# Optimization experiments

Hardware: AMD Instinct MI355X
Metric: run time of the kernel (lower is better)

The kernel has to match this reference:

```python
"""Hybrid decoder layer: sandwich-normalised parallel token mixers (Griffin RG-LRU branch + sliding-window GQA with attention sinks) merged by per-channel sigmoid gates, followed by a sandwich-normalised squared-ReLU MLP.

Inputs:  x (BATCH, SEQ, D_MODEL) float32, positions (BATCH, SEQ) int32, per-layer weights stacked on a leading DEPTH axis.
Output:  (BATCH, SEQ, D_MODEL).
"""
import jax, jax.numpy as jnp
from jax import lax
import numpy as np

D_MODEL = 2048
BATCH = 4
SEQ = 8192
DEPTH = 1

D_RNN = 2048
N_RNN_BLOCKS = 8
RNN_BLOCK = D_RNN // N_RNN_BLOCKS
CONV_WIDTH = 4
LRU_C = 8.0
N_Q_HEADS = 32
N_KV_HEADS = 4
HEAD_DIM = 64
Q_GROUP = N_Q_HEADS // N_KV_HEADS
WINDOW = 128
ATTN_BLOCK = 128
ROPE_THETA = 10000.0
D_FF = 4 * D_MODEL
RMS_EPS = 1e-6
NEG_INF = -1e30

IN_SPLITS = (D_RNN, D_RNN, N_Q_HEADS * HEAD_DIM, N_KV_HEADS * HEAD_DIM, N_KV_HEADS * HEAD_DIM, D_MODEL, D_MODEL)
IN_OFFSETS = tuple(int(o) for o in np.cumsum(IN_SPLITS)[:-1])
D_IN = int(sum(IN_SPLITS))


def rmsnorm(x, g):
    xf = x.astype(jnp.float32)
    y = xf * lax.rsqrt(jnp.mean(xf * xf, axis=-1, keepdims=True) + RMS_EPS)
    return (y * g.astype(jnp.float32)).astype(x.dtype)


def rope(x, positions):
    half = HEAD_DIM // 2
    inv_freq = ROPE_THETA ** (-jnp.arange(0, HEAD_DIM, 2, dtype=jnp.float32) / HEAD_DIM)
    ang = positions.astype(jnp.float32)[..., None] * inv_freq
    cos = jnp.cos(ang)[:, :, None, :]
    sin = jnp.sin(ang)[:, :, None, :]
    xf = x.astype(jnp.float32)
    x1, x2 = xf[..., :half], xf[..., half:]
    out = jnp.concatenate([x1 * cos - x2 * sin, x2 * cos + x1 * sin], axis=-1)
    return out.astype(x.dtype)


def causal_depthwise_conv(x, w, b):
    S = x.shape[1]
    xp = jnp.pad(x, ((0, 0), (CONV_WIDTH - 1, 0), (0, 0)))
    y = b
    for k in range(CONV_WIDTH):
        y = y + xp[:, k:k + S] * w[k]
    return y


def rg_lru(x, positions, w_a, b_a, w_x, b_x, lam):
    B, S, _ = x.shape
    xf = x.astype(jnp.float32)
    xb = xf.reshape(B, S, N_RNN_BLOCKS, RNN_BLOCK)
    r = jax.nn.sigmoid(jnp.einsum('bsni,nij->bsnj', xb, w_a.astype(jnp.float32)).reshape(B, S, D_RNN) + b_a)
    i = jax.nn.sigmoid(jnp.einsum('bsni,nij->bsnj', xb, w_x.astype(jnp.float32)).reshape(B, S, D_RNN) + b_x)
    log_a = -LRU_C * r * jax.nn.softplus(-lam.astype(jnp.float32))
    a = jnp.exp(log_a)
    mult = jnp.sqrt(-jnp.expm1(2.0 * log_a))
    reset = (positions == 0)[..., None]
    a = jnp.where(reset, 0.0, a)
    mult = jnp.where(reset, 1.0, mult)
    b = mult * (i * xf)

    def combine(left, right):
        a_l, b_l = left
        a_r, b_r = right
        return a_l * a_r, a_r * b_l + b_r

    _, h = lax.associative_scan(combine, (a, b), axis=1)
    return h.astype(x.dtype)


def sliding_window_sink_attention(q, k, v, sinks):
    B, S = q.shape[0], q.shape[1]
    T = ATTN_BLOCK
    NB = S // T
    scale = HEAD_DIM ** -0.5
    qb = q.reshape(B, NB, T, N_KV_HEADS, Q_GROUP, HEAD_DIM) * scale
    kb = k.reshape(B, NB, T, N_KV_HEADS, HEAD_DIM)
    vb = v.reshape(B, NB, T, N_KV_HEADS, HEAD_DIM)
    pad = ((0, 0), (1, 0), (0, 0), (0, 0), (0, 0))
    kk = jnp.concatenate([jnp.pad(kb, pad)[:, :-1], kb], axis=2)
    vv = jnp.concatenate([jnp.pad(vb, pad)[:, :-1], vb], axis=2)
    scores = jnp.einsum('bnqhgd,bnkhd->bnhgqk', qb, kk).astype(jnp.float32)
    qi = jnp.arange(T)[:, None]
    ki = jnp.arange(2 * T)[None, :]
    dist = qi + T - ki
    band = (dist >= 0) & (dist < WINDOW)
    not_pad = (jnp.arange(NB)[:, None, None] > 0) | (ki >= T)[None]
    valid = (band[None] & not_pad)[None, :, None, None]
    scores = jnp.where(valid, scores, NEG_INF)
    sink = sinks.astype(jnp.float32).reshape(N_KV_HEADS, Q_GROUP)[None, None, :, :, None, None]
    m = jnp.maximum(jnp.max(scores, axis=-1, keepdims=True), sink)
    p = jnp.exp(scores - m)
    denom = jnp.sum(p, axis=-1, keepdims=True) + jnp.exp(sink - m)
    probs = (p / denom).astype(v.dtype)
    out = jnp.einsum('bnhgqk,bnkhd->bnqhgd', probs, vv)
    return out.reshape(B, S, N_Q_HEADS * HEAD_DIM)


def setup_inputs(seed: int = 0) -> dict:
    key = jax.random.key(seed)
    ks = jax.random.split(key, 20)
    f32 = jnp.float32
    L = DEPTH

    def nrm(k, shape, scale):
        return jax.random.normal(k, shape, f32) * scale

    def gain(k):
        return 1.0 + 0.05 * jax.random.normal(k, (L, D_MODEL), f32)

    x = jax.random.normal(ks[0], (BATCH, SEQ, D_MODEL), f32)
    positions = jnp.broadcast_to(jnp.arange(SEQ, dtype=jnp.int32)[None, :], (BATCH, SEQ))
    u = jax.random.uniform(ks[9], (L, D_RNN), f32, 0.9, 0.999)
    a0 = u ** (1.0 / LRU_C)
    lru_lambda = jnp.log(a0) - jnp.log1p(-a0)
    return {
        "x": x,
        "positions": positions,
        "norm_mix_pre": gain(ks[1]),
        "w_in": nrm(ks[2], (L, D_MODEL, D_IN), D_MODEL ** -0.5),
        "conv_w": nrm(ks[3], (L, CONV_WIDTH, D_RNN), CONV_WIDTH ** -0.5),
        "conv_b": nrm(ks[4], (L, D_RNN), 0.01),
        "w_rg_a": nrm(ks[5], (L, N_RNN_BLOCKS, RNN_BLOCK, RNN_BLOCK), RNN_BLOCK ** -0.5),
        "b_rg_a": nrm(ks[6], (L, D_RNN), 0.01),
        "w_rg_x": nrm(ks[7], (L, N_RNN_BLOCKS, RNN_BLOCK, RNN_BLOCK), RNN_BLOCK ** -0.5),
        "b_rg_x": nrm(ks[8], (L, D_RNN), 0.01),
        "lru_lambda": lru_lambda,
        "attn_sinks": nrm(ks[10], (L, N_Q_HEADS), 0.5),
        "w_rnn_proj": nrm(ks[11], (L, D_RNN, D_MODEL), D_RNN ** -0.5),
        "w_attn_proj": nrm(ks[12], (L, N_Q_HEADS * HEAD_DIM, D_MODEL), (N_Q_HEADS * HEAD_DIM) ** -0.5),
        "w_out": nrm(ks[13], (L, D_MODEL, D_MODEL), D_MODEL ** -0.5),
        "norm_mix_post": gain(ks[14]),
        "norm_mlp_pre": gain(ks[15]),
        "w_mlp_up": nrm(ks[16], (L, D_MODEL, D_FF), D_MODEL ** -0.5),
        "w_mlp_down": nrm(ks[17], (L, D_FF, D_MODEL), D_FF ** -0.5),
        "norm_mlp_post": gain(ks[18]),
    }


def reference(x, positions, norm_mix_pre, w_in, conv_w, conv_b, w_rg_a, b_rg_a, w_rg_x, b_rg_x, lru_lambda, attn_sinks, w_rnn_proj, w_attn_proj, w_out, norm_mix_post, norm_mlp_pre, w_mlp_up, w_mlp_down, norm_mlp_post):
    B, S, _ = x.shape
    for l in range(DEPTH):
        h = rmsnorm(x, norm_mix_pre[l])
        proj = h @ w_in[l]
        xr, yr, q, k, v, g_rnn, g_attn = jnp.split(proj, IN_OFFSETS, axis=-1)
        xr = causal_depthwise_conv(xr, conv_w[l], conv_b[l])
        xr = rg_lru(xr, positions, w_rg_a[l], b_rg_a[l], w_rg_x[l], b_rg_x[l], lru_lambda[l])
        y_rnn = xr * jax.nn.gelu(yr)
        q = rope(q.reshape(B, S, N_Q_HEADS, HEAD_DIM), positions)
        k = rope(k.reshape(B, S, N_KV_HEADS, HEAD_DIM), positions)
        v = v.reshape(B, S, N_KV_HEADS, HEAD_DIM)
        y_att = sliding_window_sink_attention(q, k, v, attn_sinks[l])
        mix = jax.nn.sigmoid(g_rnn) * (y_rnn @ w_rnn_proj[l]) + jax.nn.sigmoid(g_attn) * (y_att @ w_attn_proj[l])
        x = x + rmsnorm(mix @ w_out[l], norm_mix_post[l])
        h = rmsnorm(x, norm_mlp_pre[l])
        u = jnp.square(jax.nn.relu(h @ w_mlp_up[l]))
        x = x + rmsnorm(u @ w_mlp_down[l], norm_mlp_post[l])
    return x
```

## Files before the change

### kernel.hip

```cpp
#include <hip/hip_runtime.h>
#include <hip/hip_cooperative_groups.h>
#include <cstdio>
#include <cstdint>
namespace cg = cooperative_groups;

#define LAS __attribute__((address_space(3)))
typedef unsigned short bf16_t;
typedef short bf16x8 __attribute__((ext_vector_type(8)));
typedef short s16x4 __attribute__((ext_vector_type(4)));
typedef float f32x4 __attribute__((ext_vector_type(4)));
typedef float f32x2 __attribute__((ext_vector_type(2)));
typedef float f32x16 __attribute__((ext_vector_type(16)));
typedef unsigned u32x4 __attribute__((ext_vector_type(4)));
typedef unsigned u32x2 __attribute__((ext_vector_type(2)));

constexpr int D_MODEL = 2048, BATCH = 4, SEQ = 8192, M_TOK = BATCH * SEQ;
constexpr int D_RNN = 2048, D_FF = 8192, D_IN = 10752;
constexpr int OFF_XR = 0, OFF_YR = 2048, OFF_Q = 4096, OFF_K = 6144, OFF_V = 6400, OFF_GR = 6656, OFF_GA = 8704;
constexpr float RMS_EPS = 1e-6f;
constexpr float LOG2E = 1.4426950408889634f;

constexpr size_t MiB = 1u << 20;
constexpr size_t WS_COS = 0, WS_SIN = 4 * MiB, WS_SUMA = 8 * MiB, WS_SUMB = 10 * MiB, WS_HIN = 12 * MiB;
constexpr size_t WS_WRGA = 14 * MiB, WS_WRGX = 15 * MiB, WS_WIN = 16 * MiB, WS_WRNN = 58 * MiB, WS_WATT = 66 * MiB, WS_WOUT = 74 * MiB;
// ... 211 lines not shown
};

__device__ __forceinline__ void p0_transpose_item(const float* W, int K, int N, bf16_t* WT, LAS float* scr, int item, int lane, float scale = 1.0f) {
    const int nblk = N / 32, kb = item / nblk, nb = item % nblk, k0 = 64 * kb, n0 = 32 * nb;
    float tv[32];
#pragma unroll
    for (int i = 0; i < 32; ++i) tv[i] = W[(size_t)(k0 + 2 * i + (lane >> 5)) * N + n0 + (lane & 31)];
#pragma unroll
    for (int i = 0; i < 32; ++i) scr[(2 * i + (lane >> 5)) * 33 + (lane & 31)] = tv[i] * scale;
    asm volatile("s_waitcnt lgkmcnt(0)" ::: "memory");
    const int c = lane & 7;
#pragma unroll
    for (int j = 0; j < 4; ++j) { const int n = (lane >> 3) + 8 * j; const LAS float* s = scr + (8 * c) * 33 + n;
        u32x4 o; o.x = cvt_pk_bf16(s[0 * 33], s[1 * 33]); o.y = cvt_pk_bf16(s[2 * 33], s[3 * 33]); o.z = cvt_pk_bf16(s[4 * 33], s[5 * 33]); o.w = cvt_pk_bf16(s[6 * 33], s[7 * 33]);
        *(u32x4*)(WT + (size_t)(n0 + n) * K + k0 + 8 * c) = o; }
    asm volatile("s_waitcnt lgkmcnt(0)" ::: "memory");
}

__device__ __forceinline__ void rms_row_to_bf16(const float* xrow, const float* g, bf16_t* orow, int lane) {
    const f32x4* xr = (const f32x4*)xrow + lane; const f32x4* gr = (const f32x4*)g + lane;
    f32x4 v[8]; float s = 0.f;
#pragma unroll
    for (int j = 0; j < 8; ++j) { v[j] = xr[64 * j]; s += (v[j].x * v[j].x + v[j].y * v[j].y) + (v[j].z * v[j].z + v[j].w * v[j].w); }
    const float rstd = 1.0f / sqrtf(wave_sum(s) * (1.f / D_MODEL) + RMS_EPS);
    u32x2* o8 = (u32x2*)orow + lane;
#pragma unroll
    for (int j = 0; j < 8; ++j) { const f32x4 gg = gr[64 * j]; u32x2 w; w.x = cvt_pk_bf16(v[j].x * rstd * gg.x, v[j].y * rstd * gg.y); w.y = cvt_pk_bf16(v[j].z * rstd * gg.z, v[j].w * rstd * gg.w); o8[64 * j] = w; }
}

constexpr int XC_LD = 264;
constexpr int XC_BYTES = 128 * XC_LD * 2;
__device__ __forceinline__ void rnn_tile(const Args& a, LAS unsigned char* lds, int tile, int nblk) {
    int tid_ = threadIdx.x; asm volatile("" : "+v"(tid_));
    const int tid = tid_, lane = tid & 63, w = __builtin_amdgcn_readfirstlane(tid >> 6), hi = lane >> 5, l32 = lane & 31;
    bf16_t* proj = (bf16_t*)(a.ws + WS_P);
    bf16_t* qbuf = (bf16_t*)a.out;
    LAS bf16_t* xc = (LAS bf16_t*)lds;
    LAS bf16_t* yg = (LAS bf16_t*)(lds + XC_BYTES);
    LAS unsigned* rmask = (LAS unsigned*)(lds + 2 * XC_BYTES);
    const int tok0 = tile * 128, sidx0 = (tile & 63) * 128;
#pragma unroll
    for (int i = 0; i < 8; ++i) { const int p = tid + 512 * i, row = p >> 5, c16 = p & 31;
        *(LAS u32x4*)(yg + row * XC_LD + c16 * 8) = *(const u32x4*)(proj + (size_t)(tok0 + row) * D_IN + OFF_YR + nblk * 256 + c16 * 8); }
    {
        const int cgp = tid & 31, ts = tid >> 5, ch = nblk * 256 + cgp * 8;
        float wk[4][8], bb[8];
#pragma unroll
        for (int k = 0; k < 4; ++k) { const f32x4 w0 = *(const f32x4*)(a.conv_w + k * D_RNN + ch), w1 = *(const f32x4*)(a.conv_w + k * D_RNN + ch + 4);
            wk[k][0] = w0.x; wk[k][1] = w0.y; wk[k][2] = w0.z; wk[k][3] = w0.w; wk[k][4] = w1.x; wk[k][5] = w1.y; wk[k][6] = w1.z; wk[k][7] = w1.w; }
        { const f32x4 b0 = *(const f32x4*)(a.conv_b + ch), b1 = *(const f32x4*)(a.conv_b + ch + 4); bb[0] = b0.x; bb[1] = b0.y; bb[2] = b0.z; bb[3] = b0.w; bb[4] = b1.x; bb[5] = b1.y; bb[6] = b1.z; bb[7] = b1.w; }
        u32x4 raw[11];
#pragma unroll
        for (int j = 0; j < 11; ++j) { const int tl = ts * 8 + j - 3;
            if (sidx0 + tl >= 0) raw[j] = *(const u32x4*)(proj + (size_t)(tok0 + tl) * D_IN + OFF_XR + ch); else raw[j] = (u32x4){0u, 0u, 0u, 0u}; }
#pragma unroll
        for (int j = 0; j < 8; ++j) { float y[8];
#pragma unroll
            for (int e = 0; e < 8; ++e) y[e] = bb[e];
#pragma unroll
            for (int k = 0; k < 4; ++k) { const u32x4 r = raw[j + k];
                y[0] += wk[k][0] * bflo(r.x); y[1] += wk[k][1] * bfhi(r.x); y[2] += wk[k][2] * bflo(r.y); y[3] += wk[k][3] * bfhi(r.y);
                y[4] += wk[k][4] * bflo(r.z); y[5] += wk[k][5] * bfhi(r.z); y[6] += wk[k][6] * bflo(r.w); y[7] += wk[k][7] * bfhi(r.w); }
            u32x4 o; o.x = cvt_pk_bf16(y[0], y[1]); o.y = cvt_pk_bf16(y[2], y[3]); o.z = cvt_pk_bf16(y[4], y[5]); o.w = cvt_pk_bf16(y[6], y[7]);
            *(LAS u32x4*)(xc + (ts * 8 + j) * XC_LD + cgp * 8) = o; }
        if (tid < 128) { const bool z = (a.pos[tok0 + tid] == 0); const unsigned long long bal = __ballot(z); if (lane == 0) { rmask[2 * w] = (unsigned)bal; rmask[2 * w + 1] = (unsigned)(bal >> 32); } }
    }
    __syncthreads();
    const int cl = w * 32 + l32, c = nblk * 256 + cl;
    const bf16_t* wa = (const bf16_t*)(a.ws + WS_WRGA) + ((size_t)((nblk * 8 + w) * 16) * 64 + lane) * 8;
    const bf16_t* wx = (const bf16_t*)(a.ws + WS_WRGX) + ((size_t)((nblk * 8 + w) * 16) * 64 + lane) * 8;
    const float bav = -LOG2E * a.b_rg_a[c], bxv = -LOG2E * a.b_rg_x[c];
    f32x16 ga[4], gx[4];
#pragma unroll
    for (int mb = 0; mb < 4; ++mb)
#pragma unroll
        for (int i = 0; i < 16; ++i) { ga[mb][i] = bav; gx[mb][i] = bxv; }
    bf16x8 fa[4], fx[4];
#pragma unroll
    for (int p = 0; p < 3; ++p) { fa[p] = *(const bf16x8*)(wa + 512 * p); fx[p] = *(const bf16x8*)(wx + 512 * p); }
#pragma unroll
    for (int kk = 0; kk < 16; ++kk) {
        if (kk + 3 < 16) { fa[(kk + 3) & 3] = *(const bf16x8*)(wa + 512 * (kk + 3)); fx[(kk + 3) & 3] = *(const bf16x8*)(wx + 512 * (kk + 3)); }
#pragma unroll
        for (int mb = 0; mb < 4; ++mb) {
            const bf16x8 af = *(const LAS bf16x8*)(xc + (32 * mb + l32) * XC_LD + 16 * kk + 8 * hi);
            ga[mb] = __builtin_amdgcn_mfma_f32_32x32x16_bf16(af, fa[kk & 3], ga[mb], 0, 0, 0);
            gx[mb] = __builtin_amdgcn_mfma_f32_32x32x16_bf16(af, fx[kk & 3], gx[mb], 0, 0, 0);
        }
    }
    const float nsp = -8.0f * LOG2E * log1pf(expf(-a.lam[c]));
    float H = 0.f, C = 1.f;
#pragma unroll
    for (int mb = 0; mb < 4; ++mb) {
        const unsigned mw = (unsigned)__builtin_amdgcn_readfirstlane((int)rmask[mb]);
        float av[16], bv[16];
#pragma unroll
        for (int i = 0; i < 16; ++i) {
            const int row = 8 * (i >> 2) + 4 * hi + (i & 3);
            const float r = __builtin_amdgcn_rcpf(1.0f + __builtin_amdgcn_exp2f(ga[mb][i])), ig = __builtin_amdgcn_rcpf(1.0f + __builtin_amdgcn_exp2f(gx[mb][i]));
            const float aa = __builtin_amdgcn_exp2f(nsp * r);
            const float mult = __builtin_amdgcn_sqrtf(fmaf(-aa, aa, 1.0f));
            const float xv = bf2f(xc[(32 * mb + row) * XC_LD + cl]);
            av[i] = aa; bv[i] = mult * ig * xv;
        }
        if (mw != 0u) {
#pragma unroll
            for (int i = 0; i < 16; ++i) { const int row = 8 * (i >> 2) + 4 * hi + (i & 3);
                if ((mw >> row) & 1u) { const float ig = __builtin_amdgcn_rcpf(1.0f + __builtin_amdgcn_exp2f(gx[mb][i])); av[i] = 0.f; bv[i] = ig * bf2f(xc[(32 * mb + row) * XC_LD + cl]); } }
        }
#pragma unroll
        for (int g = 0; g < 4; ++g) {
            const float As = (av[4 * g] * av[4 * g + 1]) * (av[4 * g + 2] * av[4 * g + 3]);
            const float Bs = ((bv[4 * g] * av[4 * g + 1] + bv[4 * g + 1]) * av[4 * g + 2] + bv[4 * g + 2]) * av[4 * g + 3] + bv[4 * g + 3];
            const float Ao = __shfl_xor(As, 32), Bo = __shfl_xor(Bs, 32);
            const float Alo = hi ? Ao : As, Blo = hi ? Bo : Bs, Ahi = hi ? As : Ao, Bhi = hi ? Bs : Bo;
            float hs = hi ? (H * Alo + Blo) : H, cs = hi ? (C * Alo) : C;
#pragma unroll
            for (int j = 0; j < 4; ++j) { hs = av[4 * g + j] * hs + bv[4 * g + j]; cs *= av[4 * g + j];
                const int li = (32 * mb + 8 * g + 4 * hi + j) * XC_LD + cl;
                const float gy = bf2f(yg[li]);
                xc[li] = (bf16_t)(cvt_pk_bf16(hs * gy, 0.f) & 0xffffu); yg[li] = (bf16_t)(cvt_pk_bf16(cs * gy, 0.f) & 0xffffu); }
            H = (H * Alo + Blo) * Ahi + Bhi; C *= Alo * Ahi;
        }
    }
    if (hi == 0) { ((float*)(a.ws + WS_SUMA))[(size_t)tile * D_RNN + c] = C; ((float*)(a.ws + WS_SUMB))[(size_t)tile * D_RNN + c] = H; }
    __syncthreads();
#pragma unroll
    for (int i = 0; i < 8; ++i) { const int p = tid + 512 * i, row = p >> 5, c16 = p & 31;
        *(u32x4*)(proj + (size_t)(tok0 + row) * D_IN + OFF_YR + nblk * 256 + c16 * 8) = *(const LAS u32x4*)(xc + row * XC_LD + c16 * 8);
        *(u32x4*)(qbuf + (size_t)(tok0 + row) * D_RNN + nblk * 256 + c16 * 8) = *(const LAS u32x4*)(yg + row * XC_LD + c16 * 8); }
    __syncthreads();
}
__device__ __forceinline__ void rnn_fixup(const Args& a, int bx, int G) {
    bf16_t* proj = (bf16_t*)(a.ws + WS_P); const bf16_t* qbuf = (const bf16_t*)a.out; const float* hin = (const float*)(a.ws + WS_HIN);
    int tid_ = threadIdx.x; asm volatile("" : "+v"(tid_));
    for (int idx = bx * 512 + tid_; idx < M_TOK * 256; idx += G * 512) {
        const int row = idx >> 8, c8 = (idx & 255) * 8, tile = row >> 7;
        bf16_t* pp = proj + (size_t)row * D_IN + OFF_YR + c8;
        const u32x4 p = *(const u32x4*)pp, q = *(const u32x4*)(qbuf + (size_t)row * D_RNN + c8);
        const f32x4 h0 = *(const f32x4*)(hin + (size_t)tile * D_RNN + c8), h1 = *(const f32x4*)(hin + (size_t)tile * D_RNN + c8 + 4);
        u32x4 o;
        o.x = cvt_pk_bf16(bflo(p.x) + bflo(q.x) * h0.x, bfhi(p.x) + bfhi(q.x) * h0.y); o.y = cvt_pk_bf16(bflo(p.y) + bflo(q.y) * h0.z, bfhi(p.y) + bfhi(q.y) * h0.w);
        o.z = cvt_pk_bf16(bflo(p.z) + bflo(q.z) * h1.x, bfhi(p.z) + bfhi(q.z) * h1.y); o.w = cvt_pk_bf16(bflo(p.w) + bflo(q.w) * h1.z, bfhi(p.w) + bfhi(q.w) * h1.w);
        *(u32x4*)pp = o;
    }
}

constexpr int KS_LD = 72, VT_LD = 264, VT_OFF = 256 * KS_LD * 2;
constexpr int TAB_LDB = 144, TC_OFF = VT_OFF + 64 * VT_LD * 2, TS_OFF = TC_OFF + 128 * TAB_LDB, ST_OFF = TS_OFF + 128 * TAB_LDB, ST_LDB = 144, ST_WAVE = 32 * ST_LDB;
static_assert(ST_OFF + 8 * ST_WAVE <= LDS_BYTES, "attention LDS map");
__device__ __forceinline__ void attn_item(const Args& a, LAS unsigned char* lds, int item) {
    int tid_ = threadIdx.x; asm volatile("" : "+v"(tid_));
    const int tid = tid_, lane = tid & 63, w = __builtin_amdgcn_readfirstlane(tid >> 6), hi = lane >> 5, l32 = lane & 31;
    const int b = item >> 8, nb = (item >> 2) & 63, hk = item & 3;
    bf16_t* proj = (bf16_t*)(a.ws + WS_P);
    const float* tcos = (const float*)(a.ws + WS_COS); const float* tsin = (const float*)(a.ws + WS_SIN);
    LAS bf16_t* Ks = (LAS bf16_t*)lds; LAS bf16_t* Vt = (LAS bf16_t*)(lds + VT_OFF);
    const int tok0 = b * SEQ + nb * 128;
    const int hq = hk * 8 + w;
    const float sink2 = a.sinks[hq] * LOG2E;
    const float CS = 0.125f * LOG2E;
    u32x4 qraw[4];
    LAS unsigned char* stage = lds + ST_OFF + w * ST_WAVE;
    const int st_rw = ((lane >> 3) * ST_LDB) + (lane & 7) * 16;
#define ATT_LOADQ(QQ) do { const bf16_t* qp_ = proj + (size_t)(tok0 + 32 * (QQ) + (lane >> 3)) * D_IN + OFF_Q + hq * 64 + 8 * (lane & 7); \
        _Pragma("unroll") for (int it = 0; it < 4; ++it) qraw[it] = *(const u32x4*)(qp_ + (size_t)(8 * it) * D_IN); } while (0)
    ATT_LOADQ(0);
    {
        const int key = tid >> 1, part = tid & 1;
        if (nb == 0 && key < 128) {
            const u32x4 z = (u32x4){0u, 0u, 0u, 0u};
            *(LAS u32x4*)(Ks + key * KS_LD + 16 * part) = z; *(LAS u32x4*)(Ks + key * KS_LD + 16 * part + 8) = z;
            *(LAS u32x4*)(Ks + key * KS_LD + 32 + 16 * part) = z; *(LAS u32x4*)(Ks + key * KS_LD + 32 + 16 * part + 8) = z;
#pragma unroll
            for (int e = 0; e < 32; ++e) Vt[(32 * part + e) * VT_LD + key] = 0;
        } else {
            const int tok = tok0 - 128 + key;
            const bf16_t* ksrc = proj + (size_t)tok * D_IN + OFF_K + hk * 64 + 16 * part;
            const u32x4 x1a = *(const u32x4*)(ksrc), x1b = *(const u32x4*)(ksrc + 8), x2a = *(const u32x4*)(ksrc + 32), x2b = *(const u32x4*)(ksrc + 40);
            float x1[16], x2[16], cs[16], sn[16];
            x1[0] = bflo(x1a.x); x1[1] = bfhi(x1a.x); x1[2] = bflo(x1a.y); x1[3] = bfhi(x1a.y); x1[4] = bflo(x1a.z); x1[5] = bfhi(x1a.z); x1[6] = bflo(x1a.w); x1[7] = bfhi(x1a.w);
            x1[8] = bflo(x1b.x); x1[9] = bfhi(x1b.x); x1[10] = bflo(x1b.y); x1[11] = bfhi(x1b.y); x1[12] = bflo(x1b.z); x1[13] = bfhi(x1b.z); x1[14] = bflo(x1b.w); x1[15] = bfhi(x1b.w);
            x2[0] = bflo(x2a.x); x2[1] = bfhi(x2a.x); x2[2] = bflo(x2a.y); x2[3] = bfhi(x2a.y); x2[4] = bflo(x2a.z); x2[5] = bfhi(x2a.z); x2[6] = bflo(x2a.w); x2[7] = bfhi(x2a.w);
            x2[8] = bflo(x2b.x); x2[9] = bfhi(x2b.x); x2[10] = bflo(x2b.y); x2[11] = bfhi(x2b.y); x2[12] = bflo(x2b.z); x2[13] = bfhi(x2b.z); x2[14] = bflo(x2b.w); x2[15] = bfhi(x2b.w);
#pragma unroll
            for (int q4 = 0; q4 < 4; ++q4) { const f32x4 cv = *(const f32x4*)(tcos + (size_t)tok * 32 + 16 * part + 4 * q4), sv = *(const f32x4*)(tsin + (size_t)tok * 32 + 16 * part + 4 * q4);
                cs[4 * q4] = cv.x; cs[4 * q4 + 1] = cv.y; cs[4 * q4 + 2] = cv.z; cs[4 * q4 + 3] = cv.w; sn[4 * q4] = sv.x; sn[4 * q4 + 1] = sv.y; sn[4 * q4 + 2] = sv.z; sn[4 * q4 + 3] = sv.w; }
            float o1[16], o2[16];
#pragma unroll
            for (int e = 0; e < 16; ++e) { o1[e] = x1[e] * cs[e] - x2[e] * sn[e]; o2[e] = x2[e] * cs[e] + x1[e] * sn[e]; }
            u32x4 wv;
            wv.x = cvt_pk_bf16(o1[0], o1[1]); wv.y = cvt_pk_bf16(o1[2], o1[3]); wv.z = cvt_pk_bf16(o1[4], o1[5]); wv.w = cvt_pk_bf16(o1[6], o1[7]); *(LAS u32x4*)(Ks + key * KS_LD + 16 * part) = wv;
            wv.x = cvt_pk_bf16(o1[8], o1[9]); wv.y = cvt_pk_bf16(o1[10], o1[11]); wv.z = cvt_pk_bf16(o1[12], o1[13]); wv.w = cvt_pk_bf16(o1[14], o1[15]); *(LAS u32x4*)(Ks + key * KS_LD + 16 * part + 8) = wv;
            wv.x = cvt_pk_bf16(o2[0], o2[1]); wv.y = cvt_pk_bf16(o2[2], o2[3]); wv.z = cvt_pk_bf16(o2[4], o2[5]); wv.w = cvt_pk_bf16(o2[6], o2[7]); *(LAS u32x4*)(Ks + key * KS_LD + 32 + 16 * part) = wv;
            wv.x = cvt_pk_bf16(o2[8], o2[9]); wv.y = cvt_pk_bf16(o2[10], o2[11]); wv.z = cvt_pk_bf16(o2[12], o2[13]); wv.w = cvt_pk_bf16(o2[14], o2[15]); *(LAS u32x4*)(Ks + key * KS_LD + 32 + 16 * part + 8) = wv;
            const bf16_t* vsrc = proj + (size_t)tok * D_IN + OFF_V + hk * 64 + 32 * part;
#pragma unroll
            for (int q4 = 0; q4 < 4; ++q4) { const u32x4 vv = *(const u32x4*)(vsrc + 8 * q4); LAS bf16_t* vd = Vt + (32 * part + 8 * q4) * VT_LD + key;
                vd[0 * VT_LD] = (bf16_t)(vv.x & 0xffffu); vd[1 * VT_LD] = (bf16_t)(vv.x >> 16); vd[2 * VT_LD] = (bf16_t)(vv.y & 0xffffu); vd[3 * VT_LD] = (bf16_t)(vv.y >> 16);
                vd[4 * VT_LD] = (bf16_t)(vv.z & 0xffffu); vd[5 * VT_LD] = (bf16_t)(vv.z >> 16); vd[6 * VT_LD] = (bf16_t)(vv.w & 0xffffu); vd[7 * VT_LD] = (bf16_t)(vv.w >> 16); }
        }
    }
#pragma unroll
    for (int i = 0; i < 2; ++i) { const int idx = tid + 512 * i, tk = idx >> 3, f4 = idx & 7;
        *(LAS f32x4*)(lds + TC_OFF + tk * TAB_LDB + f4 * 16) = *(const f32x4*)(tcos + (size_t)tok0 * 32 + idx * 4);
        *(LAS f32x4*)(lds + TS_OFF + tk * TAB_LDB + f4 * 16) = *(const f32x4*)(tsin + (size_t)tok0 * 32 + idx * 4); }
    __syncthreads();
#pragma unroll 1
    for (int qq = 0; qq < 4; ++qq) {
        bf16_t* obase = (bf16_t*)(a.ws + WS_H) + (size_t)(tok0 + 32 * qq + (lane >> 3)) * 2048 + hq * 64 + 8 * (lane & 7);
        bf16x8 qf[4];
#pragma unroll
        for (int it = 0; it < 4; ++it) *(LAS u32x4*)(stage + st_rw + it * 8 * ST_LDB) = qraw[it];
        u32x4 qfr[4]; f32x4 qc[4], qs[4];
#pragma unroll
        for (int dd = 0; dd < 4; ++dd) qfr[dd] = *(const LAS u32x4*)(stage + l32 * ST_LDB + (16 * dd + 8 * hi) * 2);
#pragma unroll
        for (int d2 = 0; d2 < 2; ++d2) { const int to = (32 * qq + l32) * TAB_LDB + (16 * d2 + 8 * hi) * 4;
            qc[2 * d2] = *(const LAS f32x4*)(lds + TC_OFF + to); qc[2 * d2 + 1] = *(const LAS f32x4*)(lds + TC_OFF + to + 16);
            qs[2 * d2] = *(const LAS f32x4*)(lds + TS_OFF + to); qs[2 * d2 + 1] = *(const LAS f32x4*)(lds + TS_OFF + to + 16); }
#pragma unroll
        for (int d2 = 0; d2 < 2; ++d2) {
            const f32x4 c0 = qc[2 * d2], c1 = qc[2 * d2 + 1], s0 = qs[2 * d2], s1 = qs[2 * d2 + 1];
            const float cs[8] = {c0.x, c0.y, c0.z, c0.w, c1.x, c1.y, c1.z, c1.w}, sn[8] = {s0.x, s0.y, s0.z, s0.w, s1.x, s1.y, s1.z, s1.w};
            const u32x4 r1 = qfr[d2], r2 = qfr[d2 + 2];
            const float x1[8] = {bflo(r1.x), bfhi(r1.x), bflo(r1.y), bfhi(r1.y), bflo(r1.z), bfhi(r1.z), bflo(r1.w), bfhi(r1.w)};
            const float x2[8] = {bflo(r2.x), bfhi(r2.x), bflo(r2.y), bfhi(r2.y), bflo(r2.z), bfhi(r2.z), bflo(r2.w), bfhi(r2.w)};
            float o1[8], o2[8];
#pragma unroll
            for (int e = 0; e < 8; ++e) { o1[e] = x1[e] * cs[e] - x2[e] * sn[e]; o2[e] = x2[e] * cs[e] + x1[e] * sn[e]; }
            u32x4 w1, w2;
            w1.x = cvt_pk_bf16(o1[0], o1[1]); w1.y = cvt_pk_bf16(o1[2], o1[3]); w1.z = cvt_pk_bf16(o1[4], o1[5]); w1.w = cvt_pk_bf16(o1[6], o1[7]);
            w2.x = cvt_pk_bf16(o2[0], o2[1]); w2.y = cvt_pk_bf16(o2[2], o2[3]); w2.z = cvt_pk_bf16(o2[4], o2[5]); w2.w = cvt_pk_bf16(o2[6], o2[7]);
            qf[d2] = __builtin_bit_cast(bf16x8, w1); qf[d2 + 2] = __builtin_bit_cast(bf16x8, w2);
        }
        if (qq < 3) ATT_LOADQ(qq + 1);
        f32x16 s[5];
#pragma unroll
        for (int kbi = 0; kbi < 5; ++kbi) {
#pragma unroll
            for (int i = 0; i < 16; ++i) s[kbi][i] = 0.f;
            const LAS bf16_t* kp = Ks + (32 * (qq + kbi) + l32) * KS_LD + 8 * hi;
#pragma unroll
            for (int dd = 0; dd < 4; ++dd) { const bf16x8 kf = *(const LAS bf16x8*)(kp + 16 * dd); s[kbi] = __builtin_amdgcn_mfma_f32_32x32x16_bf16(kf, qf[dd], s[kbi], 0, 0, 0); }
        }
        if (nb == 0) {
#pragma unroll
            for (int kbi = 0; kbi < 4; ++kbi) if (qq + kbi < 4) {
#pragma unroll
                for (int i = 0; i < 16; ++i) s[kbi][i] = -1e30f; }
        }
        const int tq = l32 - 4 * hi;
#pragma unroll
        for (int i = 0; i < 16; ++i) { const int rr = 8 * (i >> 2) + (i & 3); s[0][i] = (rr > tq) ? s[0][i] : -1e30f; s[4][i] = (rr <= tq) ? s[4][i] : -1e30f; }
        float mx = -1e30f;
#pragma unroll
        for (int kbi = 0; kbi < 5; ++kbi)
#pragma unroll
            for (int i = 0; i < 16; i += 2) mx = fmaxf(mx, fmaxf(s[kbi][i], s[kbi][i + 1]));
        mx = fmaxf(mx, __shfl_xor(mx, 32)); mx = fmaxf(mx * CS, sink2);
        const float nmx = -mx;
        float lsum = 0.f;
        bf16x8 pk[5][2];
#pragma unroll
        for (int kbi = 0; kbi < 5; ++kbi) {
#pragma unroll
            for (int i = 0; i < 16; ++i) { const float p = __builtin_amdgcn_exp2f(fmaf(s[kbi][i], CS, nmx)); s[kbi][i] = p; lsum += p; }
#pragma unroll
            for (int j2 = 0; j2 < 2; ++j2) { u32x4 pw;
                pw.x = cvt_pk_bf16(s[kbi][8 * j2 + 0], s[kbi][8 * j2 + 1]); pw.y = cvt_pk_bf16(s[kbi][8 * j2 + 2], s[kbi][8 * j2 + 3]);
                pw.z = cvt_pk_bf16(s[kbi][8 * j2 + 4], s[kbi][8 * j2 + 5]); pw.w = cvt_pk_bf16(s[kbi][8 * j2 + 6], s[kbi][8 * j2 + 7]);
                pk[kbi][j2] = __builtin_bit_cast(bf16x8, pw); }
        }
        lsum += __shfl_xor(lsum, 32); lsum += __builtin_amdgcn_exp2f(sink2 - mx);
        const float inv = 1.0f / lsum;
        f32x16 o[2];
#pragma unroll
        for (int db = 0; db < 2; ++db)
#pragma unroll
            for (int i = 0; i < 16; ++i) o[db][i] = 0.f;
#pragma unroll
        for (int kbi = 0; kbi < 5; ++kbi)
#pragma unroll
            for (int j2 = 0; j2 < 2; ++j2)
#pragma unroll
                for (int db = 0; db < 2; ++db) {
                    const LAS bf16_t* vp = Vt + (32 * db + l32) * VT_LD + 32 * (qq + kbi) + 16 * j2 + 4 * hi;
                    const s16x4 lo = *(const LAS s16x4*)vp, hh = *(const LAS s16x4*)(vp + 8);
                    const bf16x8 vf = (bf16x8){lo[0], lo[1], lo[2], lo[3], hh[0], hh[1], hh[2], hh[3]};
                    o[db] = __builtin_amdgcn_mfma_f32_32x32x16_bf16(vf, pk[kbi][j2], o[db], 0, 0, 0);
                }
#pragma unroll
        for (int db = 0; db < 2; ++db)
#pragma unroll
            for (int g = 0; g < 4; ++g) { u32x2 wv; wv.x = cvt_pk_bf16(o[db][4 * g] * inv, o[db][4 * g + 1] * inv); wv.y = cvt_pk_bf16(o[db][4 * g + 2] * inv, o[db][4 * g + 3] * inv);
                *(LAS u32x2*)(stage + l32 * ST_LDB + (32 * db + 8 * g + 4 * hi) * 2) = wv; }
#pragma unroll
        for (int it = 0; it < 4; ++it) { const u32x4 ov = *(const LAS u32x4*)(stage + st_rw + it * 8 * ST_LDB); *(u32x4*)(obase + (size_t)(8 * it) * 2048) = ov; }
    }
    __syncthreads();
#undef ATT_LOADQ
}

__device__ __forceinline__ void grid_barrier(unsigned* ctr, unsigned target) {
    asm volatile("s_waitcnt vmcnt(0) lgkmcnt(0)" ::: "memory");
    __syncthreads();
    if (threadIdx.x == 0) {
        __builtin_amdgcn_fence(__ATOMIC_RELEASE, "agent");
        asm volatile("s_waitcnt vmcnt(0)" ::: "memory");
        __hip_atomic_fetch_add(ctr, 1u, __ATOMIC_RELAXED, __HIP_MEMORY_SCOPE_AGENT);
        while (__hip_atomic_load(ctr, __ATOMIC_RELAXED, __HIP_MEMORY_SCOPE_AGENT) < target) __builtin_amdgcn_s_sleep(2);
        __builtin_amdgcn_fence(__ATOMIC_ACQUIRE, "agent");
        asm volatile("s_waitcnt vmcnt(0)" ::: "memory");
    }
    __syncthreads();
}
#define GRID_SYNC_CG() do { asm volatile("s_waitcnt vmcnt(0) lgkmcnt(0)" ::: "memory"); grid.sync(); __builtin_amdgcn_fence(__ATOMIC_ACQUIRE, "agent"); asm volatile("s_waitcnt vmcnt(0)" ::: "memory"); } while (0)
#define GRID_SYNC() do { ++bar_k; grid_barrier(bar_ctr, bar_k * (unsigned)gridDim.x); } while (0)
__global__ void __launch_bounds__(512, 2) fwd_megakernel(Args a) {
    extern __shared__ __attribute__((aligned(16))) unsigned char lds_raw[];
    LAS unsigned char* lds = (LAS unsigned char*)lds_raw;
    cg::grid_group grid = cg::this_grid();
    const int tid = threadIdx.x, lane = tid & 63, wave = __builtin_amdgcn_readfirstlane(tid >> 6);
    const int G = gridDim.x, bx = blockIdx.x;
    const int gw = bx * 8 + wave, NGW = G * 8;
    bf16_t* proj = (bf16_t*)(a.ws + WS_P);
    bf16_t* Hb = (bf16_t*)(a.ws + WS_H);
    unsigned* bar_ctr = (unsigned*)(a.ws + WS_CTL); unsigned bar_k = 0;

    for (int rep_ = 0; rep_ < REP_A; ++rep_) {
    {
        LAS float* scr = (LAS float*)(lds + wave * 16384);
        constexpr int I_IN = (D_MODEL / 64) * (D_IN / 32), I_SQ = (2048 / 64) * (2048 / 32), I_UP = (D_MODEL / 64) * (D_FF / 32), I_DN = (D_FF / 64) * (D_MODEL / 32);
        constexpr int NITEMS = I_IN + 3 * I_SQ + I_UP + I_DN;
        for (int it = gw; it < NITEMS; it += NGW) {
            int r = it;
            if (r < I_IN) { p0_transpose_item(a.w_in, D_MODEL, D_IN, (bf16_t*)(a.ws + WS_WIN), scr, r, lane); continue; } r -= I_IN;
            if (r < I_SQ) { p0_transpose_item(a.w_rnn, 2048, 2048, (bf16_t*)(a.ws + WS_WRNN), scr, r, lane); continue; } r -= I_SQ;
            if (r < I_SQ) { p0_transpose_item(a.w_attn, 2048, 2048, (bf16_t*)(a.ws + WS_WATT), scr, r, lane); continue; } r -= I_SQ;
            if (r < I_SQ) { p0_transpose_item(a.w_out, 2048, 2048, (bf16_t*)(a.ws + WS_WOUT), scr, r, lane); continue; } r -= I_SQ;
            if (r < I_UP) { p0_transpose_item(a.w_up, D_MODEL, D_FF, (bf16_t*)(a.ws + WS_WUP), scr, r, lane); continue; } r -= I_UP;
            p0_transpose_item(a.w_down, D_FF, D_MODEL, (bf16_t*)(a.ws + WS_WDN), scr, r, lane);
        }
        for (int v = bx * 512 + tid; v < 2 * 65536; v += G * 512) {
            const int gate = v >> 16, r = v & 65535, ln = r & 63, kk = (r >> 6) & 15, wv = (r >> 10) & 7, nb = r >> 13;
            const float* src = (gate ? a.w_rg_x : a.w_rg_a) + (size_t)nb * 65536 + (size_t)(16 * kk + 8 * (ln >> 5)) * 256 + 32 * wv + (ln & 31);
            float e[8];
#pragma unroll
            for (int q = 0; q < 8; ++q) e[q] = src[q * 256] * (-LOG2E);
            u32x4 o; o.x = cvt_pk_bf16(e[0], e[1]); o.y = cvt_pk_bf16(e[2], e[3]); o.z = cvt_pk_bf16(e[4], e[5]); o.w = cvt_pk_bf16(e[6], e[7]);
            *(u32x4*)((bf16_t*)(a.ws + (gate ? WS_WRGX : WS_WRGA)) + (size_t)r * 8) = o;
        }
        for (int m = gw; m < M_TOK; m += NGW) rms_row_to_bf16(a.x + (size_t)m * D_MODEL, a.g_pre, Hb + (size_t)m * D_MODEL, lane);
        float* tcos = (float*)(a.ws + WS_COS); float* tsin = (float*)(a.ws + WS_SIN);
        for (int i = bx * 512 + tid; i < M_TOK * 32; i += G * 512) {
            const int tok = i >> 5, f = i & 31;
            const float inv_freq = exp2f(-(float)f * (13.287712379549449f / 32.0f));
            const float ang = (float)a.pos[tok] * inv_freq;
            float sv, cv; sincosf(ang, &sv, &cv); tcos[i] = cv; tsin[i] = sv;
        }
    }
    GRID_SYNC_CG();
    }
    for (int rep_ = 0; rep_ < REP_G; ++rep_) {
    {
        pg8::Gemm g{Hb, (const bf16_t*)(a.ws + WS_WIN), M_TOK, D_IN, D_MODEL, D_MODEL}; pg8::StaticOrder S; S.init(M_TOK, D_IN, G, bx);
        pg8::EpiBf16 E{proj, D_IN, 0};
        pg8::gemm_phase<pg8::EpiBf16>(lds, g, S, E);
    }
    GRID_SYNC();
    }
    for (int rep_ = 0; rep_ < REP_B; ++rep_) {
    for (int it = bx; it < 256 * 8; it += G) rnn_tile(a, lds, it >> 3, it & 7);
    GRID_SYNC();
    }
    for (int rep_ = 0; rep_ < REP_C; ++rep_) {
    {
        if (tid < 32) {
            const int gi = bx * 32 + tid;
            if (gi < BATCH * D_RNN) {
                const int b = gi / D_RNN, ch = gi % D_RNN;
                const float* sa = (const float*)(a.ws + WS_SUMA) + (size_t)b * 64 * D_RNN + ch; const float* sb = (const float*)(a.ws + WS_SUMB) + (size_t)b * 64 * D_RNN + ch;
                float* hin = (float*)(a.ws + WS_HIN) + (size_t)b * 64 * D_RNN + ch;
                float H = 0.f;
                for (int j0 = 0; j0 < 64; j0 += 8) {
                    float av[8], bv[8];
#pragma unroll
                    for (int j = 0; j < 8; ++j) { av[j] = sa[(size_t)(j0 + j) * D_RNN]; bv[j] = sb[(size_t)(j0 + j) * D_RNN]; }
#pragma unroll
                    for (int j = 0; j < 8; ++j) { hin[(size_t)(j0 + j) * D_RNN] = H; H = H * av[j] + bv[j]; }
                }
            }
        }
        for (int it = bx; it < 1024; it += G) attn_item(a, lds, it);
    }
    GRID_SYNC();
    }
    rnn_fixup(a, bx, G);
    GRID_SYNC();
    {
        pg8::StaticOrder S; S.init(M_TOK, D_MODEL, G, bx);
        { pg8::Gemm g{proj + OFF_YR, (const bf16_t*)(a.ws + WS_WRNN), M_TOK, D_MODEL, D_RNN, D_IN};
          pg8::EpiGate E{proj + OFF_GR, nullptr, D_IN}; pg8::gemm_phase<pg8::EpiGate>(lds, g, S, E); }
        { pg8::Gemm g{Hb, (const bf16_t*)(a.ws + WS_WATT), M_TOK, D_MODEL, 2048, 2048};
          pg8::EpiGate E{proj + OFF_GA, proj + OFF_GR, D_IN}; pg8::gemm_phase<pg8::EpiGate>(lds, g, S, E); }
    }
    GRID_SYNC();
    for (int rep_ = 0; rep_ < REP_G; ++rep_) {
    {
        pg8::Gemm g{proj + OFF_GA, (const bf16_t*)(a.ws + WS_WOUT), M_TOK, D_MODEL, D_MODEL, D_IN}; pg8::StaticOrder S; S.init(M_TOK, D_MODEL, G, bx);
        pg8::EpiBf16 E{Hb, D_MODEL, 4}; pg8::gemm_phase<pg8::EpiBf16>(lds, g, S, E);
    }
    GRID_SYNC();
    }
    for (int m = gw; m < M_TOK; m += NGW) {
        const f32x4* xr = (const f32x4*)(a.x + (size_t)m * D_MODEL) + lane;
        const u32x2* tb = (const u32x2*)(Hb + (size_t)m * D_MODEL) + lane; u32x2* x1w = (u32x2*)((bf16_t*)(a.ws + WS_X1) + (size_t)m * D_MODEL) + lane;
        const f32x4* g1 = (const f32x4*)a.g_post + lane; const f32x4* g2 = (const f32x4*)a.g_mlp_pre + lane;
        f32x4 v[8]; float s = 0.f;
#pragma unroll
        for (int j = 0; j < 8; ++j) { const u32x2 t2 = tb[64 * j]; v[j] = (f32x4){bflo(t2.x), bfhi(t2.x), bflo(t2.y), bfhi(t2.y)}; s += (v[j].x * v[j].x + v[j].y * v[j].y) + (v[j].z * v[j].z + v[j].w * v[j].w); }
        const float rstd = 1.0f / sqrtf(wave_sum(s) * (1.f / D_MODEL) + RMS_EPS);
        float s2 = 0.f;
#pragma unroll
        for (int j = 0; j < 8; ++j) { const f32x4 xx = xr[64 * j], gg = g1[64 * j]; v[j] = xx + v[j] * rstd * gg;
            u32x2 w1; w1.x = cvt_pk_bf16(v[j].x, v[j].y); w1.y = cvt_pk_bf16(v[j].z, v[j].w); x1w[64 * j] = w1;
            s2 += (v[j].x * v[j].x + v[j].y * v[j].y) + (v[j].z * v[j].z + v[j].w * v[j].w); }
        const float rstd2 = 1.0f / sqrtf(wave_sum(s2) * (1.f / D_MODEL) + RMS_EPS);
        u32x2* o8 = (u32x2*)(Hb + (size_t)m * D_MODEL) + lane;
#pragma unroll
        for (int j = 0; j < 8; ++j) { const f32x4 gg = g2[64 * j]; u32x2 w; w.x = cvt_pk_bf16(v[j].x * rstd2 * gg.x, v[j].y * rstd2 * gg.y); w.y = cvt_pk_bf16(v[j].z * rstd2 * gg.z, v[j].w * rstd2 * gg.w); o8[64 * j] = w; }
    }
    GRID_SYNC();
    for (int rep_ = 0; rep_ < REP_G; ++rep_) {
    {
        pg8::Gemm g{Hb, (const bf16_t*)(a.ws + WS_WUP), M_TOK, D_FF, D_MODEL, D_MODEL}; pg8::StaticOrder S; S.init(M_TOK, D_FF, G, bx);
        pg8::EpiBf16 E{(bf16_t*)(a.ws + WS_U), D_FF, 3}; pg8::gemm_phase<pg8::EpiBf16>(lds, g, S, E);
    }
    GRID_SYNC();
    }
    for (int rep_ = 0; rep_ < REP_G; ++rep_) {
    {
        pg8::Gemm g{(const bf16_t*)(a.ws + WS_U), (const bf16_t*)(a.ws + WS_WDN), M_TOK, D_MODEL, D_FF, D_FF}; pg8::StaticOrder S; S.init(M_TOK, D_MODEL, G, bx);
        pg8::EpiBf16 E{(bf16_t*)(a.ws + WS_D), D_MODEL, 4}; pg8::gemm_phase<pg8::EpiBf16>(lds, g, S, E);
    }
    GRID_SYNC();
    }
    for (int m = gw; m < M_TOK; m += NGW) {
        f32x4* orow = (f32x4*)(a.out + (size_t)m * D_MODEL) + lane; const u32x2* dr = (const u32x2*)((const bf16_t*)(a.ws + WS_D) + (size_t)m * D_MODEL) + lane;
        const f32x4* g1 = (const f32x4*)a.g_mlp_post + lane; const u32x2* x1b = (const u32x2*)((const bf16_t*)(a.ws + WS_X1) + (size_t)m * D_MODEL) + lane;
        f32x4 v[8]; float s = 0.f;
#pragma unroll
        for (int j = 0; j < 8; ++j) { const u32x2 t2 = dr[64 * j]; v[j] = (f32x4){bflo(t2.x), bfhi(t2.x), bflo(t2.y), bfhi(t2.y)}; s += (v[j].x * v[j].x + v[j].y * v[j].y) + (v[j].z * v[j].z + v[j].w * v[j].w); }
        const float rstd = 1.0f / sqrtf(wave_sum(s) * (1.f / D_MODEL) + RMS_EPS);
#pragma unroll
        for (int j = 0; j < 8; ++j) { const f32x4 gg = g1[64 * j]; const u32x2 x2 = x1b[64 * j]; const f32x4 x1 = (f32x4){bflo(x2.x), bfhi(x2.x), bflo(x2.y), bfhi(x2.y)}; orow[64 * j] = x1 + v[j] * rstd * gg; }
    }
}

extern "C" void kernel_launch(void* const* d_in, const int* in_sizes, int n_in, void* d_out, int out_size, void* d_ws, size_t ws_size, hipStream_t stream) {
    static int grid_blocks = 0;
    if (grid_blocks == 0) {
        if (n_in != 20 || in_sizes[0] != M_TOK * D_MODEL || out_size != M_TOK * D_MODEL || ws_size < WS_END) {
            fprintf(stderr, "kernel_launch: unexpected shapes: n_in %d in0 %d out %d ws %zu (need %zu)\n", n_in, n_in > 0 ? in_sizes[0] : -1, out_size, ws_size, (size_t)WS_END); grid_blocks = -1; return; }
        int dev = 0, cus = 0, per_cu = 0;
        (void)hipGetDevice(&dev);
        (void)hipDeviceGetAttribute(&cus, hipDeviceAttributeMultiprocessorCount, dev);
        if (hipFuncSetAttribute((const void*)fwd_megakernel, hipFuncAttributeMaxDynamicSharedMemorySize, LDS_BYTES) != hipSuccess) fprintf(stderr, "kernel_launch: hipFuncSetAttribute failed\n");
        if (hipOccupancyMaxActiveBlocksPerMultiprocessor(&per_cu, (const void*)fwd_megakernel, 512, LDS_BYTES) != hipSuccess || per_cu < 1) { fprintf(stderr, "kernel_launch: occupancy query gave %d\n", per_cu); per_cu = 1; }
        (void)hipGetLastError();
        grid_blocks = cus * per_cu;
    }
    if (grid_blocks < 0) return;
    Args a{};
    a.x = (const float*)d_in[0]; a.pos = (const int*)d_in[1]; a.g_pre = (const float*)d_in[2]; a.w_in = (const float*)d_in[3]; a.conv_w = (const float*)d_in[4]; a.conv_b = (const float*)d_in[5];
    a.w_rg_a = (const float*)d_in[6]; a.b_rg_a = (const float*)d_in[7]; a.w_rg_x = (const float*)d_in[8]; a.b_rg_x = (const float*)d_in[9]; a.lam = (const float*)d_in[10]; a.sinks = (const float*)d_in[11];
    a.w_rnn = (const float*)d_in[12]; a.w_attn = (const float*)d_in[13]; a.w_out = (const float*)d_in[14]; a.g_post = (const float*)d_in[15]; a.g_mlp_pre = (const float*)d_in[16];
    a.w_up = (const float*)d_in[17]; a.w_down = (const float*)d_in[18]; a.g_mlp_post = (const float*)d_in[19];
    a.out = (float*)d_out; a.ws = (unsigned char*)d_ws;
    if (hipMemsetAsync((char*)d_ws + WS_CTL, 0, 256, stream) != hipSuccess) { fprintf(stderr, "kernel_launch: memset failed\n"); return; }
    void* args[] = {&a};
    hipError_t e = hipLaunchCooperativeKernel((const void*)fwd_megakernel, dim3(grid_blocks), dim3(512), args, LDS_BYTES, stream);
    if (e != hipSuccess) fprintf(stderr, "cooperative launch failed: %s (grid %d)\n", hipGetErrorString(e), grid_blocks);
}
```

Baseline: 4.697 ms.

## Replace flat grid barrier with hierarchical per-XCD barrier

```diff
diff --git a/kernel.hip b/kernel.hip
--- a/kernel.hip
+++ b/kernel.hip
@@ -537,6 +537,75 @@
 #undef ATT_LOADQ
 }
 
+#define XB_TMO      128
+#define XB_XCNT(j)  (256  + 64 * (j))
+#define XB_XSUB(j)  (1280 + 64 * (j))
+#define XB_XGEN(j)  (2304 + 64 * (j))
+#define XB_TOP      3328
+#define XB_TOPGEN   3392
+#define XCD_BAR_WORDS 3456
+#define XB_SPIN_CAP (1u << 18)
+
+__device__ __forceinline__ unsigned xb_ld(unsigned* p)              { return __hip_atomic_load(p, __ATOMIC_RELAXED, __HIP_MEMORY_SCOPE_AGENT); }
+__device__ __forceinline__ unsigned xb_add(unsigned* p, unsigned v) { return __hip_atomic_fetch_add(p, v, __ATOMIC_RELAXED, __HIP_MEMORY_SCOPE_AGENT); }
+__device__ __forceinline__ unsigned xb_xcc_id() { return (unsigned)__builtin_amdgcn_s_getreg((3 << 11) | 20) & 0xFu; }
+#define XB_SPIN(cond, bar) do { unsigned _sp = 0; while (cond) { __builtin_amdgcn_s_sleep(1); \
+    if ((++_sp & 255u) == 0u) { if (xb_ld(&(bar)[XB_TMO])) break; if (_sp > XB_SPIN_CAP) { atomicAdd(&(bar)[XB_TMO], 1u); break; } } } } while (0)
+
+struct XcdBarrier {
+    unsigned* bar; unsigned x;
+    volatile LAS unsigned* st;
+};
+
+__device__ __forceinline__ XcdBarrier xcd_barrier_post(unsigned* bar, volatile LAS unsigned* st) {
+    XcdBarrier b; b.bar = bar; b.x = xb_xcc_id(); b.st = st;
+    if (threadIdx.x == 0) (void)xb_add(&bar[XB_XCNT(b.x)], 1u);
+    return b;
+}
+__device__ __forceinline__ void xcd_barrier_complete(unsigned* bar, unsigned x, unsigned& nloc, unsigned& nx) {
+    const unsigned G = gridDim.x * gridDim.y * gridDim.z;
+    unsigned sum, cnt, mine, sp = 0u;
+    for (;;) {
+        sum = 0u; cnt = 0u; mine = 0u;
+#pragma unroll
+        for (unsigned j = 0; j < 16; ++j) { const unsigned c = xb_ld(&bar[XB_XCNT(j)]); sum += c; cnt += (c > 0u) ? 1u : 0u; mine = (j == x) ? c : mine; }
+        if (sum == G) break;
+        __builtin_amdgcn_s_sleep(1);
+        if ((++sp & 255u) == 0u) { if (xb_ld(&bar[XB_TMO])) break; if (sp > XB_SPIN_CAP) { atomicAdd(&bar[XB_TMO], 1u); break; } }
+    }
+    nloc = mine > 0u ? mine : 1u; nx = cnt > 0u ? cnt : 1u;
+}
+
+__device__ __forceinline__ void xcd_barrier(const XcdBarrier& b) {
+    asm volatile("s_waitcnt vmcnt(0)" ::: "memory");
+    __syncthreads();
+    if (threadIdx.x == 0) {
+        unsigned* bar = b.bar;
+        __builtin_amdgcn_s_waitcnt(0);
+        unsigned nloc = b.st[0], nx = b.st[1];
+        if (nloc == 0u) { xcd_barrier_complete(bar, b.x, nloc, nx); b.st[0] = nloc; b.st[1] = nx; }
+        const unsigned old = xb_add(&bar[XB_XSUB(b.x)], 1u);
+        const unsigned gen = old / nloc;
+        if (old + 1u == (gen + 1u) * nloc) {
+            __builtin_amdgcn_fence(__ATOMIC_RELEASE, "agent");
+            asm volatile("s_waitcnt vmcnt(0)" ::: "memory");
+            const unsigned og = xb_add(&bar[XB_TOP], 1u);
+            const unsigned tg = og / nx;
+            if (og + 1u == (tg + 1u) * nx) xb_add(&bar[XB_TOPGEN], 1u);
+            else XB_SPIN(xb_ld(&bar[XB_TOPGEN]) == tg, bar);
+            __builtin_amdgcn_fence(__ATOMIC_ACQUIRE, "agent");
+            xb_add(&bar[XB_XGEN(b.x)], 1u);
+            asm volatile("s_waitcnt vmcnt(0)" ::: "memory");
+        } else {
+            XB_SPIN(xb_ld(&bar[XB_XGEN(b.x)]) == gen, bar);
+            __builtin_amdgcn_fence(__ATOMIC_ACQUIRE, "agent");
+            asm volatile("s_waitcnt vmcnt(0)" ::: "memory");
+        }
+    }
+    __syncthreads();
+}
+
+
 __device__ __forceinline__ void grid_barrier(unsigned* ctr, unsigned target) {
     asm volatile("s_waitcnt vmcnt(0) lgkmcnt(0)" ::: "memory");
     __syncthreads();
@@ -551,7 +620,7 @@
     __syncthreads();
 }
 #define GRID_SYNC_CG() do { asm volatile("s_waitcnt vmcnt(0) lgkmcnt(0)" ::: "memory"); grid.sync(); __builtin_amdgcn_fence(__ATOMIC_ACQUIRE, "agent"); asm volatile("s_waitcnt vmcnt(0)" ::: "memory"); } while (0)
-#define GRID_SYNC() do { ++bar_k; grid_barrier(bar_ctr, bar_k * (unsigned)gridDim.x); } while (0)
+#define GRID_SYNC() xcd_barrier(xbar)
 __global__ void __launch_bounds__(512, 2) fwd_megakernel(Args a) {
     extern __shared__ __attribute__((aligned(16))) unsigned char lds_raw[];
     LAS unsigned char* lds = (LAS unsigned char*)lds_raw;
@@ -561,7 +630,11 @@
     const int gw = bx * 8 + wave, NGW = G * 8;
     bf16_t* proj = (bf16_t*)(a.ws + WS_P);
     bf16_t* Hb = (bf16_t*)(a.ws + WS_H);
-    unsigned* bar_ctr = (unsigned*)(a.ws + WS_CTL); unsigned bar_k = 0;
+    volatile LAS unsigned* xst = (volatile LAS unsigned*)(lds + LDS_BYTES - 16);
+    if (tid == 0) { xst[0] = 0u; xst[1] = 0u; }
+    __syncthreads();
+    const XcdBarrier xbar = xcd_barrier_post((unsigned*)(a.ws + WS_CTL), xst);
+    if (a.ws == nullptr) GRID_SYNC_CG();
 
     for (int rep_ = 0; rep_ < REP_A; ++rep_) {
     {
@@ -595,7 +668,7 @@
             float sv, cv; sincosf(ang, &sv, &cv); tcos[i] = cv; tsin[i] = sv;
         }
     }
-    GRID_SYNC_CG();
+    GRID_SYNC();
     }
     for (int rep_ = 0; rep_ < REP_G; ++rep_) {
     {
@@ -713,7 +786,7 @@
     a.w_rnn = (const float*)d_in[12]; a.w_attn = (const float*)d_in[13]; a.w_out = (const float*)d_in[14]; a.g_post = (const float*)d_in[15]; a.g_mlp_pre = (const float*)d_in[16];
     a.w_up = (const float*)d_in[17]; a.w_down = (const float*)d_in[18]; a.g_mlp_post = (const float*)d_in[19];
     a.out = (float*)d_out; a.ws = (unsigned char*)d_ws;
-    if (hipMemsetAsync((char*)d_ws + WS_CTL, 0, 256, stream) != hipSuccess) { fprintf(stderr, "kernel_launch: memset failed\n"); return; }
+    if (hipMemsetAsync((char*)d_ws + WS_CTL, 0, 16384, stream) != hipSuccess) { fprintf(stderr, "kernel_launch: memset failed\n"); return; }
     void* args[] = {&a};
     hipError_t e = hipLaunchCooperativeKernel((const void*)fwd_megakernel, dim3(grid_blocks), dim3(512), args, LDS_BYTES, stream);
     if (e != hipSuccess) fprintf(stderr, "cooperative launch failed: %s (grid %d)\n", hipGetErrorString(e), grid_blocks);
```

After: 4.617 ms. No clear change (-1.7%).
